# Kernel optimization log

Measured on AMD Instinct MI355X. Metric: run time of the kernel, lower is better.

## Reference

```python
"""Hybrid bidirectional encoder block: parallel head groups (Hymba-style).

A single combined input projection feeds two token mixers that read the same
RMS-normalised stream:
  * group A: grouped-query attention with per-head RMS-normalised q/k and 2-D
    axial rotary positions on a (ROWS x GRID_W) token grid, bidirectional,
    swept in 128-query blocks (meta tokens form their own leading query block);
  * group B: multi-scale centred pooling mixer (PoolFormer-style): four channel
    groups take a centred window mean (2/4/8/16 positions, cumulative-sum form)
    minus the token itself, then a per-group linear map and per-channel scale.
Each group output is RMS-normalised, concatenated, and passed through one output
projection. Then a SwiGLU FFN sub-layer; pre-RMSNorm everywhere, plain residual
adds, one final RMSNorm. 16 learned meta tokens are prepended and dropped at the end.

Inputs:  x (BATCH, SEQ, D_MODEL) float32 plus parameters.
Output:  (BATCH, SEQ, D_MODEL).
"""
import jax, jax.numpy as jnp
from jax import lax

D_MODEL = 1024
BATCH = 8
SEQ = 4096
DEPTH = 1

N_META = 16
GRID_W = 64
D_ATTN = D_MODEL // 2
N_HEADS = 8
N_KV_HEADS = 2
HEAD_DIM = D_ATTN // N_HEADS
KV_GROUP = N_HEADS // N_KV_HEADS
D_KV = N_KV_HEADS * HEAD_DIM
ROPE_AXIS_PAIRS = HEAD_DIM // 4
ROPE_THETA = 10000.0
Q_BLOCK = 128
D_POOL = D_MODEL // 2
POOL_WINDOWS = (2, 4, 8, 16)
N_POOL_GROUPS = len(POOL_WINDOWS)
POOL_GROUP = D_POOL // N_POOL_GROUPS
D_MIX = D_ATTN + D_POOL
D_IN = D_ATTN + 2 * D_KV + D_POOL
D_FF = -(-8 * D_MODEL // (3 * 256)) * 256
EPS = 1e-6


def rmsnorm(x, g):
    xf = x.astype(jnp.float32)
    y = xf * lax.rsqrt(jnp.mean(xf * xf, axis=-1, keepdims=True) + EPS)
    return (y * g.astype(jnp.float32)).astype(x.dtype)


def axial_rope_tables(L, n_real):
    rows = n_real // GRID_W
    t = jnp.arange(L, dtype=jnp.int32)
    r = t - N_META
    real = r >= 0
    row = jnp.where(real, r // GRID_W - rows // 2, 0).astype(jnp.float32)
    col = jnp.where(real, r % GRID_W - GRID_W // 2, 0).astype(jnp.float32)
    freqs = ROPE_THETA ** (-jnp.arange(ROPE_AXIS_PAIRS, dtype=jnp.float32) / ROPE_AXIS_PAIRS)
    ang = jnp.stack([row[:, None] * freqs, col[:, None] * freqs], axis=1)
    return jnp.cos(ang), jnp.sin(ang)


def apply_axial_rope(x, cos, sin):
    B, L, H, _ = x.shape
    xf = x.astype(jnp.float32).reshape(B, L, H, 2, 2, ROPE_AXIS_PAIRS)
    x0, x1 = xf[..., 0, :], xf[..., 1, :]
    c = cos[None, :, None]
    s = sin[None, :, None]
    out = jnp.stack([x0 * c - x1 * s, x0 * s + x1 * c], axis=-2)
    return out.reshape(x.shape).astype(x.dtype)


def attend_block(qb, k, v):
    B, Tq = qb.shape[0], qb.shape[1]
    qg = qb.reshape(B, Tq, N_KV_HEADS, KV_GROUP, HEAD_DIM)
    s = jnp.einsum('bqkgd,bskd->bkgqs', qg, k).astype(jnp.float32) * (HEAD_DIM ** -0.5)
    p = jax.nn.softmax(s, axis=-1).astype(v.dtype)
    o = jnp.einsum('bkgqs,bskd->bqkgd', p, v)
    return o.reshape(B, Tq, D_ATTN)


def gqa_bidirectional(q, k, v):
    B, L = q.shape[0], q.shape[1]
    n_real = L - N_META
    nb = n_real // Q_BLOCK
    out_meta = attend_block(q[:, :N_META], k, v)
    q_real = q[:, N_META:].reshape(B, nb, Q_BLOCK, N_HEADS, HEAD_DIM)
    q_real = jnp.moveaxis(q_real, 1, 0)
    out_real = lax.map(lambda qb: attend_block(qb, k, v), q_real)
    out_real = jnp.moveaxis(out_real, 0, 1).reshape(B, n_real, D_ATTN)
    return jnp.concatenate([out_meta, out_real], axis=1)


def multiscale_pool(u, w_pool):
    B, L, _ = u.shape
    t = jnp.arange(L, dtype=jnp.int32)
    diffs = []
    for gi, w in enumerate(POOL_WINDOWS):
        ug = u[..., gi * POOL_GROUP:(gi + 1) * POOL_GROUP].astype(jnp.float32)
        S = jnp.concatenate([jnp.zeros((B, 1, POOL_GROUP), jnp.float32),
                             jnp.cumsum(ug, axis=1)], axis=1)
        lo = jnp.clip(t - w // 2, 0, L)
        hi = jnp.clip(t + w - w // 2, 0, L)
        win_sum = jnp.take(S, hi, axis=1) - jnp.take(S, lo, axis=1)
        cnt = (hi - lo).astype(jnp.float32)[None, :, None]
        diffs.append(win_sum / cnt - ug)
    d = jnp.stack(diffs, axis=2).astype(u.dtype)
    y = jnp.einsum('blgc,gcd->blgd', d, w_pool)
    return y.reshape(B, L, D_POOL)


def setup_inputs(seed: int = 0) -> dict:
    key = jax.random.key(seed)
    ks = jax.random.split(key, 14)
    f32 = jnp.float32

    def gain(k, shape):
        return 1.0 + 0.05 * jax.random.normal(k, shape, f32)

    return {
        "x": jax.random.normal(ks[0], (BATCH, SEQ, D_MODEL), f32),
        "meta_tokens": jax.random.normal(ks[1], (N_META, D_MODEL), f32),
        "norm_mix": gain(ks[2], (DEPTH, D_MODEL)),
        "w_in": jax.random.normal(ks[3], (DEPTH, D_MODEL, D_IN), f32) * D_MODEL ** -0.5,
        "q_norm": gain(ks[4], (DEPTH, HEAD_DIM)),
        "k_norm": gain(ks[5], (DEPTH, HEAD_DIM)),
        "attn_out_norm": gain(ks[6], (DEPTH, D_ATTN)),
        "w_pool": jax.random.normal(ks[7], (DEPTH, N_POOL_GROUPS, POOL_GROUP, POOL_GROUP), f32) * POOL_GROUP ** -0.5,
        "pool_scale": gain(ks[8], (DEPTH, D_POOL)),
        "w_out": jax.random.normal(ks[9], (DEPTH, D_MIX, D_MODEL), f32) * D_MIX ** -0.5,
        "norm_ffn": gain(ks[10], (DEPTH, D_MODEL)),
        "w_ffn_in": jax.random.normal(ks[11], (DEPTH, D_MODEL, 2 * D_FF), f32) * D_MODEL ** -0.5,
        "w_ffn_down": jax.random.normal(ks[12], (DEPTH, D_FF, D_MODEL), f32) * D_FF ** -0.5,
        "norm_final": gain(ks[13], (D_MODEL,)),
    }


def reference(x, meta_tokens, norm_mix, w_in, q_norm, k_norm, attn_out_norm,
              w_pool, pool_scale, w_out, norm_ffn, w_ffn_in, w_ffn_down, norm_final):
    B, n_real, _ = x.shape
    meta = jnp.broadcast_to(meta_tokens[None].astype(x.dtype), (B, N_META, D_MODEL))
    h_res = jnp.concatenate([meta, x], axis=1)
    L = N_META + n_real
    cos, sin = axial_rope_tables(L, n_real)

    for l in range(DEPTH):
        h = rmsnorm(h_res, norm_mix[l])
        proj = h @ w_in[l]
        q = proj[..., :D_ATTN].reshape(B, L, N_HEADS, HEAD_DIM)
        k = proj[..., D_ATTN:D_ATTN + D_KV].reshape(B, L, N_KV_HEADS, HEAD_DIM)
        v = proj[..., D_ATTN + D_KV:D_ATTN + 2 * D_KV].reshape(B, L, N_KV_HEADS, HEAD_DIM)
        u = proj[..., D_ATTN + 2 * D_KV:]

        q = apply_axial_rope(rmsnorm(q, q_norm[l]), cos, sin)
        k = apply_axial_rope(rmsnorm(k, k_norm[l]), cos, sin)
        attn = rmsnorm(gqa_bidirectional(q, k, v), attn_out_norm[l])
        pool = rmsnorm(multiscale_pool(u, w_pool[l]), pool_scale[l])

        mixed = jnp.concatenate([attn, pool], axis=-1)
        h_res = h_res + mixed @ w_out[l]

        h = rmsnorm(h_res, norm_ffn[l])
        gu = h @ w_ffn_in[l]
        h_res = h_res + (jax.nn.silu(gu[..., :D_FF]) * gu[..., D_FF:]) @ w_ffn_down[l]

    return rmsnorm(h_res, norm_final)[:, N_META:]
```

## Files before the change

### kernel.hip

```cpp
#include <hip/hip_runtime.h>
#include <hip/hip_cooperative_groups.h>
#include <cstdio>
#include <cstdint>
namespace cg = cooperative_groups;

typedef unsigned short bf16_t;
typedef float f32x4 __attribute__((ext_vector_type(4)));
typedef unsigned u32x4 __attribute__((ext_vector_type(4)));

constexpr int NB = 8, SEQ = 4096, DM = 1024, NMETA = 16;
constexpr int MR = NB * SEQ;
constexpr int MP = 33024;
constexpr int DATT = 512, DKV = 128, DPOOL = 512, DIN = 1280, DFF = 2816;
constexpr int LKEYS = SEQ + NMETA;
constexpr float EPS = 1e-6f;
constexpr float C2 = 0.125f * 1.4426950408889634f;

constexpr size_t MiB = 1u << 20;
constexpr size_t WS_ROPE = 1 * MiB;
constexpr size_t WS_WIN = 2 * MiB, WS_WOUT = 5 * MiB, WS_WFI = 7 * MiB, WS_WFD = 18 * MiB, WS_WPOOL = 23 * MiB + 512 * 1024;
constexpr size_t WS_HN = 24 * MiB;
constexpr size_t WS_Q = 89 * MiB;
constexpr size_t WS_K = 122 * MiB;
constexpr size_t WS_V = 131 * MiB;
// ... 453 lines not shown
__device__ __forceinline__ s16x4 vtr(lds_cptr p){ return __builtin_bit_cast(s16x4,__builtin_amdgcn_ds_read_tr16_b64_v4i16((__attribute__((address_space(3))) v4i16_t*)p)); }
__device__ __forceinline__ float rowmax(const f32x16&p0,const f32x16&p1){
  float a=max3f(p0[0],p0[1],p1[0]),b=max3f(p0[2],p0[3],p1[1]);a=max3f(a,p1[2],p1[3]);
  #pragma unroll
  for(int r=4;r<16;r+=4){a=max3f(a,p0[r],p0[r+1]);b=max3f(b,p0[r+2],p0[r+3]);a=max3f(a,p1[r],p1[r+1]);b=max3f(b,p1[r+2],p1[r+3]);}
  const float m=max2f(a,b);
  auto rr=__builtin_amdgcn_permlane32_swap(__float_as_uint(m),__float_as_uint(m),false,false);
  return max2f(__uint_as_float(rr[0]),__uint_as_float(rr[1]));
}
__device__ __forceinline__ void pv(f32x16*o,int vb,bf16x8 pa0,bf16x8 pa1,bf16x8 pa2,bf16x8 pa3){
  #pragma unroll
  for(int d0=0;d0<2;++d0){s16x4 lo[4],hi[4];
    #pragma unroll
    for(int ks=0;ks<4;++ks){
      asm volatile("ds_read_b64_tr_b16 %0,%1 offset:%c2":"=&v"(lo[ks]):"v"(vb),"i"(d0*4096+ks*1024):"memory");
      asm volatile("ds_read_b64_tr_b16 %0,%1 offset:%c2":"=&v"(hi[ks]):"v"(vb),"i"(d0*4096+ks*1024+512):"memory");}
    asm volatile("s_waitcnt lgkmcnt(0)":::"memory");SBAR();
    #define PK(k) (bf16x8){lo[k][0],lo[k][1],lo[k][2],lo[k][3],hi[k][0],hi[k][1],hi[k][2],hi[k][3]}
    o[d0]=__builtin_amdgcn_mfma_f32_32x32x16_bf16(pa0,PK(0),o[d0],0,0,0);
    o[d0]=__builtin_amdgcn_mfma_f32_32x32x16_bf16(pa1,PK(1),o[d0],0,0,0);
    o[d0]=__builtin_amdgcn_mfma_f32_32x32x16_bf16(pa2,PK(2),o[d0],0,0,0);
    o[d0]=__builtin_amdgcn_mfma_f32_32x32x16_bf16(pa3,PK(3),o[d0],0,0,0);
    #undef PK
  }
}

#ifndef ATTN_STORE16
#define ATTN_STORE16(p,v) (*(u32x4*)(p)=(v))
#endif
template<int THRL> __device__ __forceinline__ void attn_unit(int b,int kvh,int rb,const bf16*Q,const bf16*__restrict__ K,const bf16*__restrict__ V,char*shm){
  int tid_=threadIdx.x; asm volatile("":"+v"(tid_));
  const int tid=tid_,lane=tid&63,r32=lane&31,hi=lane>>5; const int wid=__builtin_amdgcn_readfirstlane(tid>>6);
  const long rowbase=(long)b*4096; const int q0=rb*64; const int h=kvh*4+(wid>>1);
  const bf16*Qw=Q+(rowbase+q0+(wid&1)*QBLK)*QP+h*D;
  const bf16*Kh=K+rowbase*KP+kvh*D,*Vh=V+rowbase*KP+kvh*D;
  const long metaoff=((long)32768-rowbase)*KP;
  const unsigned lds0=(unsigned)(uintptr_t)shm;
  float*wsf=(float*)(shm+LDS_WS)+wid*64;
  const bf16*ksrc=Kh+(long)lane*KP+wid*8;
  const bf16*vsrc=Vh+(long)(16*(wid&3)+(lane>>2))*KP+(wid>>2)*32+(lane&3)*8;
  const unsigned kdst=lds0+LDS_K+wid*1024, vdst=lds0+LDS_V+wid*1024;
  #define DMA_K(t,slot) glds16(ksrc+((t)<NREAL?(long)(t)*KVBLK*KP:metaoff),(unsigned)__builtin_amdgcn_readfirstlane(kdst+(slot)))
  #define DMA_V(t,slot) glds16(vsrc+((t)<NREAL?(long)(t)*KVBLK*KP:metaoff),(unsigned)__builtin_amdgcn_readfirstlane(vdst+(slot)))
  const int vb0=(int)(lds0+LDS_V)+((lane>>4)&1)*32+(lane&3)*8+(4*hi+((lane&15)>>2))*64;
  const char*Kbase=shm+LDS_K; bf16x8 kf[8];
  const lds_cptr shm3=(lds_cptr)shm; const lds_cptr kp0=shm3+LDS_K+hi*1024+r32*16; const lds_cptr vp0=shm3+LDS_V+((lane>>4)&1)*32+(lane&3)*8+(4*hi+((lane&15)>>2))*64;
  DMA_K(0,0);DMA_V(0,0);DMA_K(1,SLOTB);
  bf16x8 qr[4];
  #pragma unroll
  for(int d0=0;d0<4;++d0)qr[d0]=*reinterpret_cast<const bf16x8*>(&Qw[(long)r32*QP+d0*16+hi*8]);
  float mhat=0.f,l_reg=0.f;f32x16 o[2];o[0]=f32x16{};o[1]=f32x16{};f32x16 negm=f32x16{};asm volatile("":"+v"(negm));
  #define CMASK(P0,P1,t) do{ if((t)==NT-1)mmask(P0,P1); }while(0)
  bool resc=false;
  #define START(P0,P1) do{ const float rm=rowmax(P0,P1); resc=false; \
    { const float dl=rm; mhat=fadd_s(mhat,dl); \
      _Pragma("unroll") for(int r=0;r<16;++r){P0[r]=fsub_s(P0[r],dl);P1[r]=fsub_s(P1[r],dl);} \
      _Pragma("unroll") for(int r=0;r<16;++r)negm[r]=-mhat; asm volatile("":"+v"(negm)); } \
    _Pragma("unroll") for(int r=0;r<16;++r)P0[r]=__builtin_amdgcn_exp2f(P0[r]); }while(0)
  #define RESC() do{ if(resc){ asm volatile("s_waitcnt lgkmcnt(0)":::"memory"); \
      _Pragma("unroll") for(int d_=0;d_<2;++d_) _Pragma("unroll") for(int r=0;r<16;++r)o[d_][r]*=wsf[crow(r,hi)]; } }while(0)
  f32x16 pA0,pA1,pB0,pB1;
  int sl_prev=0,sl_cur=0,sl_next=SLOTB;
  #define ROT() do{sl_prev=sl_cur;sl_cur=sl_next;sl_next=(sl_next==(NSLOT-1)*SLOTB)?0:sl_next+SLOTB;}while(0)
  DMA_K(2,2*SLOTB);
  WAIT_BAR(3);
  qkt(pA0,pA1,Kbase,qr,negm,r32,hi);asm volatile("s_nop 15\n\ts_nop 7":"+v"(pA0),"+v"(pA1));CMASK(pA0,pA1,0);
  START(pA0,pA1);
  _Pragma("unroll") for(int r=0;r<16;++r)pA1[r]=__builtin_amdgcn_exp2f(pA1[r]);
  WAIT_BAR(0);
  DMA_K(3,0);DMA_V(1,SLOTB);
  ROT();
  kload8(kf,kp0+sl_cur);
  WAIT_BAR(2);
  s16x4 vlo[8],vhi[8]; u32x4 pw0,pw1,pw2,pw3;
  #define PKW(P,B) cvtpk_s(P[B],P[B+1])
  #define PAF(k) __builtin_bit_cast(bf16x8,pw##k)
  #define VFR(i) (bf16x8){vlo[i][0],vlo[i][1],vlo[i][2],vlo[i][3],vhi[i][0],vhi[i][1],vhi[i][2],vhi[i][3]}
  #define PIN(x) asm volatile("":"+v"(x))
  #define MX3(a,b,c) __builtin_fmaxf(__builtin_fmaxf((a),(b)),(c))
  #define GAPA(MF,A0,A1,A2,A3,W0,W1,PW) do{ MF; sacc+=A0; sacc+=A1; sacc+=A2; sacc+=A3; PIN(sacc); W0; W1; PIN(PW); SBAR(); }while(0)
  #define EX(v) __builtin_amdgcn_exp2f(v)
  #define GAPB(MF,X,B) do{ MF; X[B]=EX(X[B]); X[B+1]=EX(X[B+1]); X[B+2]=EX(X[B+2]); X[B+3]=EX(X[B+3]); PIN(X); SBAR(); }while(0)
  #define VRD(i) do{ vlo[i]=vtr(vp_+(((i)>>2)*4096+((i)&3)*1024)); vhi[i]=vtr(vp_+(((i)>>2)*4096+((i)&3)*1024+512)); }while(0)
  #define KRD(G,j) do{ if(G){ kload2(kf,kp0+sl_next,j); SBAR(); } }while(0)
  #define STEP(C0,C1,P0,P1,t,GK,GV,GL) do{ SBAR(); \
    const lds_cptr vp_=vp0+sl_prev; \
    VRD(0); SBAR(); float sacc=(P0[0]+P0[1]); \
    GAPA(C0=__builtin_amdgcn_mfma_f32_32x32x16_bf16(kf[0],qr[0],negm,0,0,0), P0[2],P0[3],P0[4],P0[5],     pw0[0]=PKW(P0,0), pw0[1]=PKW(P0,2), pw0); \
    VRD(4); SBAR(); GAPA(C1=__builtin_amdgcn_mfma_f32_32x32x16_bf16(kf[1],qr[0],negm,0,0,0), P0[6],P0[7],P0[8],P0[9],     pw0[2]=PKW(P0,4), pw0[3]=PKW(P0,6), pw0); \
    VRD(1); SBAR(); GAPA(C0=__builtin_amdgcn_mfma_f32_32x32x16_bf16(kf[2],qr[1],C0,0,0,0),   P0[10],P0[11],P0[12],P0[13], pw1[0]=PKW(P0,8), pw1[1]=PKW(P0,10), pw1); \
    VRD(5); SBAR(); GAPA(C1=__builtin_amdgcn_mfma_f32_32x32x16_bf16(kf[3],qr[1],C1,0,0,0),   P0[14],P0[15],P1[0],P1[1],   pw1[2]=PKW(P0,12),pw1[3]=PKW(P0,14), pw1); \
    VRD(2); SBAR(); GAPA(C0=__builtin_amdgcn_mfma_f32_32x32x16_bf16(kf[4],qr[2],C0,0,0,0),   P1[2],P1[3],P1[4],P1[5],     pw2[0]=PKW(P1,0), pw2[1]=PKW(P1,2), pw2); \
    VRD(6); SBAR(); GAPA(C1=__builtin_amdgcn_mfma_f32_32x32x16_bf16(kf[5],qr[2],C1,0,0,0),   P1[6],P1[7],P1[8],P1[9],     pw2[2]=PKW(P1,4), pw2[3]=PKW(P1,6), pw2); \
    VRD(3); SBAR(); GAPA(C0=__builtin_amdgcn_mfma_f32_32x32x16_bf16(kf[6],qr[3],C0,0,0,0),   P1[10],P1[11],P1[12],P1[13], pw3[0]=PKW(P1,8), pw3[1]=PKW(P1,10), pw3); \
    VRD(7); SBAR(); GAPA(C1=__builtin_amdgcn_mfma_f32_32x32x16_bf16(kf[7],qr[3],C1,0,0,0),   P1[14],P1[15],0.f,0.f,       pw3[2]=PKW(P1,12),pw3[3]=PKW(P1,14), pw3); \
    l_reg+=sacc; \
    if(GK){DMA_K((t)+3,sl_cur);} if(GV){DMA_V((t)+1,sl_next);} \
    CMASK(C0,C1,t); \
    { float a=MX3(C0[0],C0[1],C1[0]),b=MX3(C0[2],C0[3],C1[1]); a=MX3(a,C1[2],C1[3]); \
      _Pragma("unroll") for(int r=4;r<16;r+=4){a=MX3(a,C0[r],C0[r+1]);b=MX3(b,C0[r+2],C0[r+3]);a=MX3(a,C1[r],C1[r+1]);b=MX3(b,C1[r+2],C1[r+3]);} \
      float rm=__builtin_fmaxf(a,b); { auto rr=__builtin_amdgcn_permlane32_swap(__float_as_uint(rm),__float_as_uint(rm),false,false); rm=__builtin_fmaxf(__uint_as_float(rr[0]),__uint_as_float(rr[1])); } \
      resc=false; \
      if(__builtin_expect(__any(rm>(float)THRL),0)){ const float dl=__builtin_fmaxf(rm,0.f); mhat+=dl; \
        _Pragma("unroll") for(int r=0;r<16;++r){C0[r]-=dl;C1[r]-=dl;} \
        _Pragma("unroll") for(int r=0;r<16;++r)negm[r]=-mhat; asm volatile("":"+v"(negm)); \
        const float f=__builtin_amdgcn_exp2f(-dl); l_reg*=f; if(hi==0)wsf[r32]=f; resc=true; } } \
    SBAR(); \
    GAPB(o[0]=__builtin_amdgcn_mfma_f32_32x32x16_bf16(PAF(0),VFR(0),o[0],0,0,0), C0,0); \
    GAPB(o[1]=__builtin_amdgcn_mfma_f32_32x32x16_bf16(PAF(0),VFR(4),o[1],0,0,0), C0,4); \
    KRD(GL,0); GAPB(o[0]=__builtin_amdgcn_mfma_f32_32x32x16_bf16(PAF(1),VFR(1),o[0],0,0,0), C0,8); \
    KRD(GL,1); GAPB(o[1]=__builtin_amdgcn_mfma_f32_32x32x16_bf16(PAF(1),VFR(5),o[1],0,0,0), C0,12); \
    KRD(GL,2); GAPB(o[0]=__builtin_amdgcn_mfma_f32_32x32x16_bf16(PAF(2),VFR(2),o[0],0,0,0), C1,0); \
    KRD(GL,3); GAPB(o[1]=__builtin_amdgcn_mfma_f32_32x32x16_bf16(PAF(2),VFR(6),o[1],0,0,0), C1,4); \
    GAPB(o[0]=__builtin_amdgcn_mfma_f32_32x32x16_bf16(PAF(3),VFR(3),o[0],0,0,0), C1,8); \
    GAPB(o[1]=__builtin_amdgcn_mfma_f32_32x32x16_bf16(PAF(3),VFR(7),o[1],0,0,0), C1,12); \
    }while(0)
  int t=1;
  #undef CMASK
  #define CMASK(P0,P1,t) do{}while(0)
  for(;t+5<NT;t+=2){
    STEP(pB0,pB1,pA0,pA1,t,true,true,true);     WAIT_BAR(2); RESC(); ROT();
    STEP(pA0,pA1,pB0,pB1,t+1,true,true,true);   WAIT_BAR(2); RESC(); ROT();
  }
  #undef CMASK
  #define CMASK(P0,P1,t) do{ if((t)==NT-1)mmask(P0,P1); }while(0)
  #define ENDW(tt) do{ if((tt)+3<NT){WAIT_BAR(2);} else if((tt)+2<NT){WAIT_BAR(1);} else {WAIT_BAR(0);} }while(0)
  for(;t+2<NT;t+=2){
    STEP(pB0,pB1,pA0,pA1,t,(t+3<NT),(t+1<NT),(t+1<NT));       ENDW(t);   RESC(); ROT();
    STEP(pA0,pA1,pB0,pB1,t+1,(t+4<NT),(t+2<NT),(t+2<NT));     ENDW(t+1); RESC(); ROT();
  }
  STEP(pB0,pB1,pA0,pA1,NT-2,false,true,true); WAIT_BAR(0); RESC(); ROT();
  STEP(pA0,pA1,pB0,pB1,NT-1,false,false,false); RESC();
  { float sacc=pA0[0]+pA0[1]; _Pragma("unroll") for(int r=2;r<16;++r)sacc+=pA0[r]; _Pragma("unroll") for(int r=0;r<16;++r)sacc+=pA1[r]; l_reg+=sacc;
    pw0=(u32x4){PKW(pA0,0),PKW(pA0,2),PKW(pA0,4),PKW(pA0,6)};pw1=(u32x4){PKW(pA0,8),PKW(pA0,10),PKW(pA0,12),PKW(pA0,14)};pw2=(u32x4){PKW(pA1,0),PKW(pA1,2),PKW(pA1,4),PKW(pA1,6)};pw3=(u32x4){PKW(pA1,8),PKW(pA1,10),PKW(pA1,12),PKW(pA1,14)};
    SBAR(); pv(o,vb0+sl_cur,PAF(0),PAF(1),PAF(2),PAF(3)); }
  #undef PKW
  #undef PAF
  #undef VFR
  #undef PIN
  #undef MX3
  #undef GAPA
  #undef GAPB
  #undef EX
  #undef VRD
  #undef KRD
  #undef STEP
  #undef ENDW
  {auto rr=__builtin_amdgcn_permlane32_swap(__float_as_uint(l_reg),__float_as_uint(l_reg),false,false);l_reg=__uint_as_float(rr[0])+__uint_as_float(rr[1]);}
  if(hi==0)wsf[32+r32]=l_reg;asm volatile("s_waitcnt lgkmcnt(0)":::"memory");
  float rli[16];
  #pragma unroll
  for(int r=0;r<16;++r)rli[r]=__builtin_amdgcn_rcpf(wsf[32+crow(r,hi)]);
  { char*ob=shm+LDS_OB+((wid&1)*QBLK)*OB_PITCH+h*128;
    #pragma unroll
    for(int r=0;r<16;++r){const int orow=crow(r,hi);
      #pragma unroll
      for(int d0=0;d0<2;++d0)*(bf16*)(ob+orow*OB_PITCH+(d0*32+r32)*2)=__float2bfloat16(o[d0][r]*rli[r]);} }
  asm volatile("s_waitcnt lgkmcnt(0)\n\ts_barrier":::"memory");
  #undef DMA_K
  #undef DMA_V
  #undef CMASK
  #undef START
  #undef RESC
  #undef ROT
}
constexpr int ATTN_LDS_BYTES=LDS_BYTES;
__device__ __forceinline__ void attn_rows_out(long m0,const float*gain,unsigned short*MIX,char*shm){
  int tid_=threadIdx.x; asm volatile("":"+v"(tid_));
  const int tid=tid_,lane=tid&63; const int wid=__builtin_amdgcn_readfirstlane(tid>>6);
  const f32x4v g0=*(const f32x4v*)(gain+lane*8),g1=*(const f32x4v*)(gain+lane*8+4);
  #pragma unroll
  for(int i=0;i<8;++i){ const int row=wid*8+i;
    const u32x4 v=*(const u32x4*)(shm+LDS_OB+row*OB_PITCH+lane*16);
    float f[8]; f[0]=__uint_as_float(v[0]<<16);f[1]=__uint_as_float(v[0]&0xffff0000u);f[2]=__uint_as_float(v[1]<<16);f[3]=__uint_as_float(v[1]&0xffff0000u);
    f[4]=__uint_as_float(v[2]<<16);f[5]=__uint_as_float(v[2]&0xffff0000u);f[6]=__uint_as_float(v[3]<<16);f[7]=__uint_as_float(v[3]&0xffff0000u);
    float ss=0.f;
    #pragma unroll
    for(int j=0;j<8;++j)ss+=f[j]*f[j];
    #pragma unroll
    for(int o_=1;o_<64;o_<<=1)ss+=__shfl_xor(ss,o_);
    const float rs=1.0f/sqrtf(ss*(1.f/512.f)+1e-6f);
    u32x4 w; w[0]=cvtpk_s(f[0]*rs*g0[0],f[1]*rs*g0[1]); w[1]=cvtpk_s(f[2]*rs*g0[2],f[3]*rs*g0[3]); w[2]=cvtpk_s(f[4]*rs*g1[0],f[5]*rs*g1[1]); w[3]=cvtpk_s(f[6]*rs*g1[2],f[7]*rs*g1[3]);
    *(u32x4*)(MIX+(m0+row)*1024+lane*8)=w; }
  asm volatile("s_waitcnt lgkmcnt(0)\n\ts_barrier":::"memory");
}
template<int THRL=8> __device__ __forceinline__ void attn_phase(char*lds,const bf16*Q,const bf16*K,const bf16*V,const float*gain,unsigned short*MIX,int vcu,int ncu){
  for(int blk=vcu;blk<512;blk+=ncu){ const int b=blk>>6, rb=blk&63;
    attn_unit<THRL>(b,0,rb,Q,K,V,lds); attn_unit<THRL>(b,1,rb,Q,K,V,lds);
    attn_rows_out((long)b*4096+rb*64,gain,MIX,lds); }
}
#undef SBAR
#undef WAIT_BAR
}

__device__ __forceinline__ void pool_phase(LAS unsigned char* lds, const bf16_t* U, const bf16_t* WPT, const float* pscale, bf16_t* MIX) {
    int tid_ = threadIdx.x; asm volatile("" : "+v"(tid_));
    const int tid = tid_, lane = tid & 63, wid = __builtin_amdgcn_readfirstlane(tid >> 6);
    const int fr = lane & 15, fq = lane >> 4;
    constexpr int PITCH = 1040;
    LAS float* red = (LAS float*)(lds + 80 * PITCH);
    const int mt = wid & 3, gsel = wid >> 2;
    for (int blk = blockIdx.x; blk < MR / 64; blk += gridDim.x) {
        const int m0 = blk * 64, b = m0 >> 12, s0 = m0 & (SEQ - 1);
#pragma unroll
        for (int i = 0; i < 10; ++i) {
            const int idx = i * 512 + tid, row = idx >> 6, c = idx & 63, p = s0 - 8 + row;
            u32x4 v = (u32x4){0u, 0u, 0u, 0u};
            if (p < SEQ) { const int grow = p >= 0 ? b * SEQ + p : MR + NMETA + p; v = *(const u32x4*)(U + (size_t)grow * DPOOL + c * 8); }
            *(LAS u32x4*)(lds + row * PITCH + c * 16) = v;
        }
        __syncthreads();
        f32x4 acc[2][8];
#pragma unroll
        for (int gi = 0; gi < 2; ++gi)
#pragma unroll
            for (int nt = 0; nt < 8; ++nt) acc[gi][nt] = (f32x4){0.f, 0.f, 0.f, 0.f};
        const int tl = mt * 16 + fr;
#pragma unroll
        for (int gi = 0; gi < 2; ++gi) {
            const int g = gi == 0 ? gsel : 3 - gsel, w2 = 1 << g;
            int cnt = SEQ - (s0 + tl) + w2; cnt = cnt < 2 * w2 ? cnt : 2 * w2;
            const float inv = 1.0f / (float)cnt;
            for (int ks = 0; ks < 4; ++ks) {
                pg8::bf16x8 bfr[8];
#pragma unroll
                for (int nt = 0; nt < 8; ++nt) bfr[nt] = *(const pg8::bf16x8*)(WPT + ((size_t)(g * 128 + nt * 16 + fr) * 128 + ks * 32 + 8 * fq));
                const int chb = g * 128 + ks * 32 + 8 * fq;
                float sum[8];
#pragma unroll
                for (int j = 0; j < 8; ++j) sum[j] = 0.f;
                LAS const unsigned char* base = lds + (tl + 8 - w2) * PITCH + chb * 2;
#pragma unroll 2
                for (int r = 0; r < 2 * w2; ++r) {
                    const u32x4 v = *(LAS const u32x4*)(base + r * PITCH);
                    sum[0] += __uint_as_float(v.x << 16); sum[1] += __uint_as_float(v.x & 0xffff0000u); sum[2] += __uint_as_float(v.y << 16); sum[3] += __uint_as_float(v.y & 0xffff0000u);
                    sum[4] += __uint_as_float(v.z << 16); sum[5] += __uint_as_float(v.z & 0xffff0000u); sum[6] += __uint_as_float(v.w << 16); sum[7] += __uint_as_float(v.w & 0xffff0000u);
                }
                const u32x4 sv = *(LAS const u32x4*)(lds + (tl + 8) * PITCH + chb * 2);
                u32x4 aw;
                aw.x = pg8::cvt_pk_bf16(sum[0] * inv - __uint_as_float(sv.x << 16), sum[1] * inv - __uint_as_float(sv.x & 0xffff0000u));
                aw.y = pg8::cvt_pk_bf16(sum[2] * inv - __uint_as_float(sv.y << 16), sum[3] * inv - __uint_as_float(sv.y & 0xffff0000u));
                aw.z = pg8::cvt_pk_bf16(sum[4] * inv - __uint_as_float(sv.z << 16), sum[5] * inv - __uint_as_float(sv.z & 0xffff0000u));
                aw.w = pg8::cvt_pk_bf16(sum[6] * inv - __uint_as_float(sv.w << 16), sum[7] * inv - __uint_as_float(sv.w & 0xffff0000u));
                const pg8::bf16x8 a = __builtin_bit_cast(pg8::bf16x8, aw);
#pragma unroll
                for (int nt = 0; nt < 8; ++nt) acc[gi][nt] = __builtin_amdgcn_mfma_f32_16x16x32_bf16(a, bfr[nt], acc[gi][nt], 0, 0, 0);
            }
        }
        float ps[4];
#pragma unroll
        for (int reg = 0; reg < 4; ++reg) { float s = 0.f;
#pragma unroll
            for (int gi = 0; gi < 2; ++gi)
#pragma unroll
                for (int nt = 0; nt < 8; ++nt) s += acc[gi][nt][reg] * acc[gi][nt][reg];
            s += __shfl_xor(s, 1); s += __shfl_xor(s, 2); s += __shfl_xor(s, 4); s += __shfl_xor(s, 8);
            ps[reg] = s; }
        if (fr == 0) {
#pragma unroll
            for (int reg = 0; reg < 4; ++reg) red[(mt * 16 + fq * 4 + reg) * 2 + gsel] = ps[reg];
        }
        __syncthreads();
        float rs[4];
#pragma unroll
        for (int reg = 0; reg < 4; ++reg) { const int row = mt * 16 + fq * 4 + reg; rs[reg] = 1.0f / sqrtf((red[row * 2] + red[row * 2 + 1]) * (1.f / DPOOL) + EPS); }
#pragma unroll
        for (int gi = 0; gi < 2; ++gi) {
            const int g = gi == 0 ? gsel : 3 - gsel;
#pragma unroll
            for (int nt = 0; nt < 8; ++nt) {
                const int ch = g * 128 + nt * 16 + fr; const float sc = pscale[ch];
#pragma unroll
                for (int reg = 0; reg < 4; ++reg) *(LAS bf16_t*)(lds + (mt * 16 + fq * 4 + reg) * PITCH + ch * 2) = (bf16_t)f2bf(acc[gi][nt][reg] * rs[reg] * sc);
            }
        }
        __syncthreads();
#pragma unroll
        for (int i = 0; i < 8; ++i) {
            const int idx = i * 512 + tid, row = idx >> 6, c = idx & 63;
            const u32x4 v = *(LAS const u32x4*)(lds + row * PITCH + c * 16);
            *(u32x4*)(MIX + (size_t)(m0 + row) * DM + DATT + c * 8) = v;
        }
        __syncthreads();
    }
}

__device__ __forceinline__ void final_norm(float* out, const float* ssq, const float* g) {
    int tid_ = threadIdx.x; asm volatile("" : "+v"(tid_));
    const int lane = tid_ & 63, gw = blockIdx.x * 8 + (tid_ >> 6), NGW = gridDim.x * 8;
    f32x4 gv[4];
#pragma unroll
    for (int j = 0; j < 4; ++j) gv[j] = *((const f32x4*)g + lane + 64 * j);
    for (int m = gw; m < MR; m += NGW) {
        float t = 0.f;
#pragma unroll
        for (int i = 0; i < 16; ++i) t += ssq[(size_t)m * 16 + i];
        const float rs = 1.0f / sqrtf(t * (1.f / DM) + EPS);
        f32x4* xr = (f32x4*)(out + (size_t)m * DM) + lane;
#pragma unroll
        for (int j = 0; j < 4; ++j) xr[64 * j] = xr[64 * j] * rs * gv[j];
    }
}

__global__ void __launch_bounds__(NTHREADS, 2) fwd_kernel(Args args) {
    extern __shared__ __attribute__((aligned(16))) unsigned char lds_raw[];
    float* lds = (float*)lds_raw;
    cg::grid_group grid = cg::this_grid();
    unsigned char* ws = args.ws;
    const float* x = args.in[0]; const float* meta = args.in[1]; const float* norm_mix = args.in[2]; const float* w_in = args.in[3];
    const float* q_norm = args.in[4]; const float* k_norm = args.in[5]; const float* attn_out_norm = args.in[6]; const float* w_pool = args.in[7];
    const float* pool_scale = args.in[8]; const float* w_out = args.in[9]; const float* norm_ffn = args.in[10]; const float* w_ffn_in = args.in[11];
    const float* w_ffn_down = args.in[12]; const float* norm_final = args.in[13];
    float* rope = (float*)(ws + WS_ROPE);
    bf16_t* HN = (bf16_t*)(ws + WS_HN); bf16_t* Q = (bf16_t*)(ws + WS_Q); bf16_t* K = (bf16_t*)(ws + WS_K); bf16_t* V = (bf16_t*)(ws + WS_V);
    bf16_t* U = (bf16_t*)(ws + WS_U); bf16_t* MIX = (bf16_t*)(ws + WS_MIX); bf16_t* A2 = (bf16_t*)(ws + WS_A2); bf16_t* ACT = (bf16_t*)(ws + WS_ACT);
    float* SSQ2 = (float*)(ws + WS_SSQ2); float* SSQ3 = (float*)(ws + WS_SSQ3);

    bf16_t* WIN = (bf16_t*)(ws + WS_WIN); bf16_t* WOUT = (bf16_t*)(ws + WS_WOUT); bf16_t* WFI = (bf16_t*)(ws + WS_WFI); bf16_t* WFD = (bf16_t*)(ws + WS_WFD);
    LAS unsigned char* ldsl = (LAS unsigned char*)lds_raw;
    rope_table(rope);
    bf16_t* WPT = (bf16_t*)(ws + WS_WPOOL);
    convert_weights(ldsl, w_in, w_out, w_ffn_in, norm_ffn, w_ffn_down, WIN, WOUT, WFI, WFD, w_pool, WPT);
    rms_rows_p0(x, meta, norm_mix, HN);
    grid.sync();
    { pg8::Gemm g{HN, WIN, MP, DIN, DM}; pg8::StaticOrder S; S.init(MP, DIN, (int)gridDim.x, (int)blockIdx.x); EpiInG e{q_norm, k_norm, rope, Q, K, V, U};
      pg8::gemm_phase<EpiInG, pg8::StaticOrder, PG8_ALIGN, PG8_SP2>(ldsl, g, S, e); }
    grid.sync();
    { const int G = (int)gridDim.x, bx = (int)blockIdx.x; const int vcu = (G % 8 == 0) ? (bx % 8) * (G / 8) + bx / 8 : bx;
      attn_body::attn_phase<8>((char*)lds_raw, (const attn_body::bf16*)Q, (const attn_body::bf16*)K, (const attn_body::bf16*)V, attn_out_norm, MIX, vcu, G); }
    pool_phase(ldsl, U, WPT, pool_scale, MIX);
    grid.sync();
    { pg8::Gemm g{MIX, WOUT, MR, DM, DM}; pg8::StaticOrder S; S.init(MR, DM, (int)gridDim.x, (int)blockIdx.x); EpiOutG e{x, args.out, A2, SSQ2};
      pg8::gemm_phase<EpiOutG, pg8::StaticOrder, PG8_ALIGN, PG8_SP2>(ldsl, g, S, e); }
    grid.sync();
    { pg8::Gemm g{A2, WFI, MR, 2 * DFF, DM}; pg8::StaticOrder S; S.init(MR, 2 * DFF, (int)gridDim.x, (int)blockIdx.x); EpiFfnInG e{SSQ2, ACT};
      pg8::gemm_phase<EpiFfnInG, pg8::StaticOrder, PG8_ALIGN, PG8_SP2>(ldsl, g, S, e); }
    grid.sync();
    { pg8::Gemm g{ACT, WFD, MR, DM, DFF}; pg8::StaticOrder S; S.init(MR, DM, (int)gridDim.x, (int)blockIdx.x); EpiDownG e{args.out, SSQ3};
      pg8::gemm_phase<EpiDownG, pg8::StaticOrder, PG8_ALIGN, PG8_SP2>(ldsl, g, S, e); }
    grid.sync();
    final_norm(args.out, SSQ3, norm_final);
}

extern "C" void kernel_launch(void* const* d_in, const int* in_sizes, int n_in, void* d_out, int out_size, void* d_ws, size_t ws_size, hipStream_t stream) {
    static int grid = 0;
    if (grid == 0) {
        int dev = 0, cus = 0, per_cu = 0;
        hipGetDevice(&dev);
        hipDeviceGetAttribute(&cus, hipDeviceAttributeMultiprocessorCount, dev);
        hipFuncSetAttribute((const void*)fwd_kernel, hipFuncAttributeMaxDynamicSharedMemorySize, LDS_BYTES);
        hipOccupancyMaxActiveBlocksPerMultiprocessor(&per_cu, (const void*)fwd_kernel, NTHREADS, LDS_BYTES);
        if (per_cu < 1) { fprintf(stderr, "kernel_launch: occupancy query says %d blocks per CU\n", per_cu); per_cu = 1; }
        (void)hipGetLastError();
        grid = cus;
    }
    Args a{};
    for (int i = 0; i < 14; ++i) a.in[i] = (const float*)d_in[i];
    a.out = (float*)d_out; a.ws = (unsigned char*)d_ws;
    void* params[] = {&a};
    hipError_t e = hipLaunchCooperativeKernel((const void*)fwd_kernel, dim3(grid), dim3(NTHREADS), params, LDS_BYTES, stream);
    if (e != hipSuccess) fprintf(stderr, "cooperative launch failed: %s (grid %d)\n", hipGetErrorString(e), grid);
}
```

Baseline: 1.352 ms.

## Replace cooperative grid.sync with hierarchical per-XCD atomic barrier

Five of the six grid-wide barriers are replaced with a custom two-level barrier. Blocks first arrive on a per-XCD counter, then one leader per XCD arrives on a top-level counter, with generation words and sleep-based spinning. The aim is to cut the cross-die atomic traffic and latency of cg grid.sync between phases. It adds a memset of the barrier workspace before each launch. It also carries risk: it relies on the XCC_ID hardware register and on the first 16 KiB of the workspace, and a timeout escape can silently break the synchronisation.

New measurement: 1.222 ms. 9.6% less time.

```diff
diff --git a/kernel.hip b/kernel.hip
--- a/kernel.hip
+++ b/kernel.hip
@@ -779,10 +779,82 @@
     }
 }
 
+#define XB_TMO      128
+#define XB_XCNT(j)  (256  + 64 * (j))
+#define XB_XSUB(j)  (1280 + 64 * (j))
+#define XB_XGEN(j)  (2304 + 64 * (j))
+#define XB_TOP      3328
+#define XB_TOPGEN   3392
+#define XCD_BAR_WORDS 3456
+#define XB_SPIN_CAP (1u << 18)
+
+__device__ __forceinline__ unsigned xb_ld(unsigned* p)              { return __hip_atomic_load(p, __ATOMIC_RELAXED, __HIP_MEMORY_SCOPE_AGENT); }
+__device__ __forceinline__ unsigned xb_add(unsigned* p, unsigned v) { return __hip_atomic_fetch_add(p, v, __ATOMIC_RELAXED, __HIP_MEMORY_SCOPE_AGENT); }
+__device__ __forceinline__ unsigned xb_xcc_id() { return (unsigned)__builtin_amdgcn_s_getreg((3 << 11) | 20) & 0xFu; }
+#define XB_SPIN(cond, bar) do { unsigned _sp = 0; while (cond) { __builtin_amdgcn_s_sleep(1); \
+    if ((++_sp & 255u) == 0u) { if (xb_ld(&(bar)[XB_TMO])) break; if (_sp > XB_SPIN_CAP) { atomicAdd(&(bar)[XB_TMO], 1u); break; } } } } while (0)
+
+struct XcdBarrier {
+    unsigned* bar; unsigned x;
+    volatile LAS unsigned* st;
+};
+
+__device__ __forceinline__ XcdBarrier xcd_barrier_post(unsigned* bar, volatile LAS unsigned* st) {
+    XcdBarrier b; b.bar = bar; b.x = xb_xcc_id(); b.st = st;
+    if (threadIdx.x == 0) (void)xb_add(&bar[XB_XCNT(b.x)], 1u);
+    return b;
+}
+__device__ __forceinline__ void xcd_barrier_complete(unsigned* bar, unsigned x, unsigned& nloc, unsigned& nx) {
+    const unsigned G = gridDim.x * gridDim.y * gridDim.z;
+    unsigned sum, cnt, mine, sp = 0u;
+    for (;;) {
+        sum = 0u; cnt = 0u; mine = 0u;
+#pragma unroll
+        for (unsigned j = 0; j < 16; ++j) { const unsigned c = xb_ld(&bar[XB_XCNT(j)]); sum += c; cnt += (c > 0u) ? 1u : 0u; mine = (j == x) ? c : mine; }
+        if (sum == G) break;
+        __builtin_amdgcn_s_sleep(1);
+        if ((++sp & 255u) == 0u) { if (xb_ld(&bar[XB_TMO])) break; if (sp > XB_SPIN_CAP) { atomicAdd(&bar[XB_TMO], 1u); break; } }
+    }
+    nloc = mine > 0u ? mine : 1u; nx = cnt > 0u ? cnt : 1u;
+}
+
+__device__ __forceinline__ void xcd_barrier(const XcdBarrier& b) {
+    asm volatile("s_waitcnt vmcnt(0)" ::: "memory");
+    __syncthreads();
+    if (threadIdx.x == 0) {
+        unsigned* bar = b.bar;
+        __builtin_amdgcn_s_waitcnt(0);
+        unsigned nloc = b.st[0], nx = b.st[1];
+        if (nloc == 0u) { xcd_barrier_complete(bar, b.x, nloc, nx); b.st[0] = nloc; b.st[1] = nx; }
+        const unsigned old = xb_add(&bar[XB_XSUB(b.x)], 1u);
+        const unsigned gen = old / nloc;
+        if (old + 1u == (gen + 1u) * nloc) {
+            __builtin_amdgcn_fence(__ATOMIC_RELEASE, "agent");
+            asm volatile("s_waitcnt vmcnt(0)" ::: "memory");
+            const unsigned og = xb_add(&bar[XB_TOP], 1u);
+            const unsigned tg = og / nx;
+            if (og + 1u == (tg + 1u) * nx) xb_add(&bar[XB_TOPGEN], 1u);
+            else XB_SPIN(xb_ld(&bar[XB_TOPGEN]) == tg, bar);
+            __builtin_amdgcn_fence(__ATOMIC_ACQUIRE, "agent");
+            xb_add(&bar[XB_XGEN(b.x)], 1u);
+            asm volatile("s_waitcnt vmcnt(0)" ::: "memory");
+        } else {
+            XB_SPIN(xb_ld(&bar[XB_XGEN(b.x)]) == gen, bar);
+            __builtin_amdgcn_fence(__ATOMIC_ACQUIRE, "agent");
+            asm volatile("s_waitcnt vmcnt(0)" ::: "memory");
+        }
+    }
+    __syncthreads();
+}
+
 __global__ void __launch_bounds__(NTHREADS, 2) fwd_kernel(Args args) {
     extern __shared__ __attribute__((aligned(16))) unsigned char lds_raw[];
     float* lds = (float*)lds_raw;
     cg::grid_group grid = cg::this_grid();
+    volatile LAS unsigned* MISC = (volatile LAS unsigned*)((LAS unsigned char*)lds_raw + 131072 + 320);
+    if (threadIdx.x < 32) MISC[threadIdx.x] = 0u;
+    __syncthreads();
+    XcdBarrier xbar = xcd_barrier_post((unsigned*)args.ws, MISC + 8);
     unsigned char* ws = args.ws;
     const float* x = args.in[0]; const float* meta = args.in[1]; const float* norm_mix = args.in[2]; const float* w_in = args.in[3];
     const float* q_norm = args.in[4]; const float* k_norm = args.in[5]; const float* attn_out_norm = args.in[6]; const float* w_pool = args.in[7];
@@ -802,20 +874,20 @@
     grid.sync();
     { pg8::Gemm g{HN, WIN, MP, DIN, DM}; pg8::StaticOrder S; S.init(MP, DIN, (int)gridDim.x, (int)blockIdx.x); EpiInG e{q_norm, k_norm, rope, Q, K, V, U};
       pg8::gemm_phase<EpiInG, pg8::StaticOrder, PG8_ALIGN, PG8_SP2>(ldsl, g, S, e); }
-    grid.sync();
+    xcd_barrier(xbar);
     { const int G = (int)gridDim.x, bx = (int)blockIdx.x; const int vcu = (G % 8 == 0) ? (bx % 8) * (G / 8) + bx / 8 : bx;
       attn_body::attn_phase<8>((char*)lds_raw, (const attn_body::bf16*)Q, (const attn_body::bf16*)K, (const attn_body::bf16*)V, attn_out_norm, MIX, vcu, G); }
     pool_phase(ldsl, U, WPT, pool_scale, MIX);
-    grid.sync();
+    xcd_barrier(xbar);
     { pg8::Gemm g{MIX, WOUT, MR, DM, DM}; pg8::StaticOrder S; S.init(MR, DM, (int)gridDim.x, (int)blockIdx.x); EpiOutG e{x, args.out, A2, SSQ2};
       pg8::gemm_phase<EpiOutG, pg8::StaticOrder, PG8_ALIGN, PG8_SP2>(ldsl, g, S, e); }
-    grid.sync();
+    xcd_barrier(xbar);
     { pg8::Gemm g{A2, WFI, MR, 2 * DFF, DM}; pg8::StaticOrder S; S.init(MR, 2 * DFF, (int)gridDim.x, (int)blockIdx.x); EpiFfnInG e{SSQ2, ACT};
       pg8::gemm_phase<EpiFfnInG, pg8::StaticOrder, PG8_ALIGN, PG8_SP2>(ldsl, g, S, e); }
-    grid.sync();
+    xcd_barrier(xbar);
     { pg8::Gemm g{ACT, WFD, MR, DM, DFF}; pg8::StaticOrder S; S.init(MR, DM, (int)gridDim.x, (int)blockIdx.x); EpiDownG e{args.out, SSQ3};
       pg8::gemm_phase<EpiDownG, pg8::StaticOrder, PG8_ALIGN, PG8_SP2>(ldsl, g, S, e); }
-    grid.sync();
+    xcd_barrier(xbar);
     final_norm(args.out, SSQ3, norm_final);
 }
 
@@ -831,6 +903,7 @@
         (void)hipGetLastError();
         grid = cus;
     }
+    if (hipMemsetAsync(d_ws, 0, 16384, stream) != hipSuccess) { fprintf(stderr, "kernel_launch: hipMemsetAsync failed\n"); return; }
     Args a{};
     for (int i = 0; i < 14; ++i) a.in[i] = (const float*)d_in[i];
     a.out = (float*)d_out; a.ws = (unsigned char*)d_ws;
```
